# Optimization experiments

Measured on AMD Instinct MI355X. Metric: run time of the kernel, lower is better.

Reference implementation:

```python
import jax, jax.numpy as jnp
from jax import lax
import numpy as np

D_MODEL = 1024
BATCH = 8
SEQ = 2048
DEPTH = 4

GRID_W = 64
CTX_LEN = 256
HEAD_DIM = 64
MIX_WIDTH = D_MODEL
A_HEADS = MIX_WIDTH // (2 * HEAD_DIM)
A_WIDTH = A_HEADS * HEAD_DIM
DECAY_LORA = 64
ICLR_LORA = 64
GATE_LORA = 128
B_HEADS = MIX_WIDTH // (2 * HEAD_DIM)
B_KV_HEADS = 2
WINDOW = 128
BLOCK = 128
C_HEADS = MIX_WIDTH // (2 * HEAD_DIM)
NA_KH = 8
NA_KW = 16
NA_QC = 16
NA_KC = 32
D_HEADS = MIX_WIDTH // (2 * HEAD_DIM)
D_KV_HEADS = 2
D_FF = 4 * D_MODEL
ROPE_BASE = 10000.0
NORM_EPS = 1e-6
GN_EPS = 64e-5
NEG_INF = -1e30
ATTN_SCALE = HEAD_DIM ** -0.5
N_EVEN = (DEPTH + 1) // 2
N_ODD = DEPTH // 2
A_IN = 3 * A_WIDTH + 2 * DECAY_LORA + 2 * ICLR_LORA + GATE_LORA
B_IN = (B_HEADS + 2 * B_KV_HEADS) * HEAD_DIM
C_IN = 3 * C_HEADS * HEAD_DIM
D_IN = (D_HEADS + 2 * D_KV_HEADS) * HEAD_DIM
EVEN_IN = A_IN + B_IN
ODD_IN = C_IN + D_IN
A_SPLITS = (A_WIDTH, 2 * A_WIDTH, 3 * A_WIDTH, 3 * A_WIDTH + 2 * DECAY_LORA,
            3 * A_WIDTH + 2 * DECAY_LORA + 2 * ICLR_LORA)


def rms_norm(x, g):
    xf = x.astype(jnp.float32)
    y = xf * lax.rsqrt(jnp.mean(xf * xf, axis=-1, keepdims=True) + NORM_EPS)
    return (y * g.astype(jnp.float32)).astype(x.dtype)


def modulate(h, gain, shift, scale):
    return rms_norm(h, gain) * (1 + scale) + shift


def sqrelu_mlp(u, w1, w2):
    return jnp.square(jax.nn.relu(u @ w1)) @ w2


def axial_angles(n_tok):
    t = jnp.arange(n_tok, dtype=jnp.int32)
    n_freq = HEAD_DIM // 4
    inv_freq = ROPE_BASE ** (-jnp.arange(n_freq, dtype=jnp.float32) / n_freq)
    row = (t // GRID_W).astype(jnp.float32)[:, None] * inv_freq
    col = (t % GRID_W).astype(jnp.float32)[:, None] * inv_freq
    return row, col


def _rotate(x, ang):
    f = ang.shape[-1]
    cos = jnp.cos(ang)[None, :, None, :]
    sin = jnp.sin(ang)[None, :, None, :]
    x1 = x[..., :f].astype(jnp.float32)
    x2 = x[..., f:].astype(jnp.float32)
    return jnp.concatenate([x1 * cos - x2 * sin, x1 * sin + x2 * cos], axis=-1).astype(x.dtype)


def axial_rope(x, ang):
    half = HEAD_DIM // 2
    return jnp.concatenate([_rotate(x[..., :half], ang[0]), _rotate(x[..., half:], ang[1])], axis=-1)


def split_qkv(p, hq, hkv):
    bn, s, _ = p.shape
    q, k, v = jnp.split(p, [hq * HEAD_DIM, (hq + hkv) * HEAD_DIM], axis=-1)
    return (q.reshape(bn, s, hq, HEAD_DIM), k.reshape(bn, s, hkv, HEAD_DIM), v.reshape(bn, s, hkv, HEAD_DIM))


def softmax_with_sink(s, sink):
    sk = jnp.broadcast_to(sink.astype(jnp.float32)[:, :, None, None], s.shape[:-1] + (1,))
    return jax.nn.softmax(jnp.concatenate([s, sk], axis=-1), axis=-1)[..., :-1]


def context_attention(q, k, v, sink=None):
    bn, l, h, d = q.shape
    hkv = k.shape[2]
    qg = q.reshape(bn, l, hkv, h // hkv, d)
    s = jnp.einsum('blkgd,bckd->bkglc', qg, k).astype(jnp.float32) * ATTN_SCALE
    p = jax.nn.softmax(s, axis=-1) if sink is None else softmax_with_sink(s, sink)
    o = jnp.einsum('bkglc,bckd->blkgd', p.astype(v.dtype), v)
    return o.reshape(bn, l, h * d)


def centred_shift(p, mu_prev, mu_next):
    prev = jnp.pad(p, ((0, 0), (1, 0), (0, 0)))[:, :-1]
    nxt = jnp.pad(p, ((0, 0), (0, 1), (0, 0)))[:, 1:]
    return p + mu_prev * (prev - p) + mu_next * (nxt - p)


def rwkv7_prepare(pa, prm):
    p = centred_shift(pa, prm['mu_prev'], prm['mu_next']).astype(jnp.float32)
    bn, s, _ = p.shape
    r, k, v, wl, al, gl = jnp.split(p, A_SPLITS, axis=-1)
    wl = wl.reshape(bn, s, 2, DECAY_LORA)
    al = al.reshape(bn, s, 2, ICLR_LORA)
    w_raw = prm['w0'] + jnp.einsum('bsdl,dlc->bsdc', jnp.tanh(wl), prm['w2'])
    decay = jnp.exp(-jnp.exp(-jax.nn.softplus(-w_raw) - 0.5))
    iclr = jax.nn.sigmoid(prm['a0'] + jnp.einsum('bsdl,dlc->bsdc', al, prm['a2']))
    g = jax.nn.sigmoid(gl) @ prm['g2']
    kk = (k * prm['k_k']).reshape(bn, s, A_HEADS, HEAD_DIM)
    kk = kk / jnp.maximum(jnp.sqrt(jnp.sum(kk * kk, axis=-1, keepdims=True)), 1e-12)
    k_dir = k[:, :, None, :] * (1 + (iclr - 1) * prm['k_a'])
    heads = lambda t: t.reshape(t.shape[:-1] + (A_HEADS, HEAD_DIM))
    return dict(r=heads(r), v=heads(v), g=g, kk=kk, k=heads(k_dir), w=heads(decay), a=heads(iclr))


def rwkv7_scan(f, d, s0, reverse):
    def step(state, inp):
        r_t, w_t, k_t, v_t, kk_t, a_t = inp
        sa = jnp.einsum('bhvk,bhk->bhv', state, -kk_t)
        state = (state * w_t[:, :, None, :] + sa[..., None] * (kk_t * a_t)[:, :, None, :]
                 + v_t[..., None] * k_t[:, :, None, :])
        return state, jnp.einsum('bhvk,bhk->bhv', state, r_t)
    seq = (f['r'], f['w'][:, :, d], f['k'][:, :, d], f['v'], f['kk'], f['a'][:, :, d])
    xs = tuple(jnp.moveaxis(t, 1, 0) for t in seq)
    s_last, ys = lax.scan(step, s0, xs, reverse=reverse)
    return s_last, jnp.moveaxis(ys, 0, 1)


def rwkv7_output(f, y, prm, dtype):
    bn, s = y.shape[:2]
    mu = jnp.mean(y, axis=-1, keepdims=True)
    var = jnp.mean(jnp.square(y - mu), axis=-1, keepdims=True)
    yn = ((y - mu) * lax.rsqrt(var + GN_EPS)).reshape(bn, s, A_WIDTH) * prm['gn_w'] + prm['gn_b']
    bonus = jnp.sum(f['r'][:, :, None] * f['k'] * prm['r_k'], axis=(2, 4))
    yn = yn + (bonus[..., None] * f['v']).reshape(bn, s, A_WIDTH)
    return (yn * f['g']).astype(dtype)


def rwkv7_mixer(pa_ctx, pa_lat, prm, need_ctx):
    fc = rwkv7_prepare(pa_ctx, prm)
    fl = rwkv7_prepare(pa_lat, prm)
    zero = jnp.zeros((pa_lat.shape[0], A_HEADS, HEAD_DIM, HEAD_DIM), jnp.float32)
    s_cf, yc_f = rwkv7_scan(fc, 0, zero, False)
    _, yl_f = rwkv7_scan(fl, 0, s_cf, False)
    s_cb, yc_b = rwkv7_scan(fc, 1, zero, True)
    _, yl_b = rwkv7_scan(fl, 1, s_cb, True)
    out_lat = rwkv7_output(fl, yl_f + yl_b, prm, pa_lat.dtype)
    out_ctx = rwkv7_output(fc, yc_f + yc_b, prm, pa_ctx.dtype) if need_ctx else None
    return out_lat, out_ctx


def banded_window_attention(q, k, v, k_ctx, v_ctx, sink):
    bn, s, h, d = q.shape
    hkv = k.shape[2]
    nb = s // BLOCK
    qb = q.reshape(bn, nb, BLOCK, hkv, h // hkv, d)

    def band(t):
        tp = jnp.pad(t, ((0, 0), (BLOCK, BLOCK), (0, 0), (0, 0)))
        return jnp.concatenate([tp[:, j * BLOCK: j * BLOCK + s].reshape(bn, nb, BLOCK, hkv, d)
                                for j in range(3)], axis=2)
    kb, vb = band(k), band(v)
    qi = np.arange(BLOCK)[:, None]
    kj = np.arange(3 * BLOCK)[None, :]
    kpos = (np.arange(nb) * BLOCK)[:, None, None] - BLOCK + kj[None]
    ok = (np.abs(kj - BLOCK - qi) <= WINDOW)[None] & (kpos >= 0) & (kpos < s)
    s_lat = jnp.einsum('bnqkgd,bnjkd->bnkgqj', qb, kb).astype(jnp.float32) * ATTN_SCALE
    s_lat = jnp.where(ok[None, :, None, None], s_lat, NEG_INF)
    s_ctx = jnp.einsum('bnqkgd,bckd->bnkgqc', qb, k_ctx).astype(jnp.float32) * ATTN_SCALE
    p = softmax_with_sink(jnp.concatenate([s_lat, s_ctx], axis=-1), sink)
    p_lat, p_ctx = p[..., :3 * BLOCK].astype(v.dtype), p[..., 3 * BLOCK:].astype(v.dtype)
    o = (jnp.einsum('bnkgqj,bnjkd->bnqkgd', p_lat, vb)
         + jnp.einsum('bnkgqc,bckd->bnqkgd', p_ctx, v_ctx))
    return o.reshape(bn, s, h * d)


def neighbourhood_tables(rows):
    kh = min(NA_KH, rows)
    r = np.arange(rows)
    row_idx = np.clip(r - kh // 2, 0, rows - kh)[:, None] + np.arange(kh)[None, :]
    dr = row_idx - r[:, None] + NA_KH - 1
    ncb = GRID_W // NA_QC
    q_col = np.arange(ncb)[:, None] * NA_QC + np.arange(NA_QC)[None, :]
    key_col = (np.clip(np.arange(ncb) * NA_QC - NA_KW // 2, 0, GRID_W - NA_KC)[:, None]
               + np.arange(NA_KC)[None, :])
    win_start = np.clip(q_col - NA_KW // 2, 0, GRID_W - NA_KW)[:, :, None]
    kc = key_col[:, None, :]
    col_ok = (kc >= win_start) & (kc < win_start + NA_KW)
    dc = np.clip(kc - q_col[:, :, None] + NA_KW - 1, 0, 2 * NA_KW - 2)
    return row_idx, dr, key_col, col_ok, dc


def neighbourhood_attention(q, k, v, k_ctx, v_ctx, rpb):
    bn, s, h, d = q.shape
    rows = s // GRID_W
    ncb = GRID_W // NA_QC
    row_idx, dr, key_col, col_ok, dc = neighbourhood_tables(rows)
    kh = row_idx.shape[1]

    def gather(t):
        return t.reshape(bn, rows, GRID_W, h, d)[:, row_idx][:, :, :, key_col]
    kg, vg = gather(k), gather(v)
    qg = q.reshape(bn, rows, ncb, NA_QC, h, d)
    s_lat = jnp.einsum('brmqhd,brtmjhd->brmhqtj', qg, kg).astype(jnp.float32) * ATTN_SCALE
    bias = rpb[:, dr[:, None, None, :, None], dc[None, :, :, None, :]]
    s_lat = s_lat + bias.transpose(1, 2, 0, 3, 4, 5).astype(jnp.float32)
    s_lat = jnp.where(col_ok[:, None, :, None, :], s_lat, NEG_INF)
    s_lat = s_lat.reshape(s_lat.shape[:-2] + (kh * NA_KC,))
    s_ctx = jnp.einsum('brmqhd,bchd->brmhqc', qg, k_ctx).astype(jnp.float32) * ATTN_SCALE
    p = jax.nn.softmax(jnp.concatenate([s_lat, s_ctx], axis=-1), axis=-1)
    p_lat = p[..., :kh * NA_KC].reshape(p.shape[:-1] + (kh, NA_KC)).astype(v.dtype)
    p_ctx = p[..., kh * NA_KC:].astype(v.dtype)
    o = (jnp.einsum('brmhqtj,brtmjhd->brmqhd', p_lat, vg)
         + jnp.einsum('brmhqc,bchd->brmqhd', p_ctx, v_ctx))
    return o.reshape(bn, s, h * d)


def global_block_attention(q, k, v, k_ctx, v_ctx):
    bn, s, h, d = q.shape
    hkv = k.shape[2]
    nb = s // BLOCK
    k_all = jnp.concatenate([k_ctx, k], axis=1)
    v_all = jnp.concatenate([v_ctx, v], axis=1)
    qb = q.reshape(bn, nb, BLOCK, hkv, h // hkv, d).transpose(1, 0, 2, 3, 4, 5)

    def one_block(qblk):
# ... rest of the reference not shown
```

## Files before the change

### kernel.hip

```cpp
#include <hip/hip_runtime.h>
#include <hip/hip_cooperative_groups.h>
#include <cstdio>
#include <cstdint>
namespace cg = cooperative_groups;

namespace pg8 {
#define PG8_LAS __attribute__((address_space(3)))
typedef unsigned short bf16_t;
typedef short bf16x8 __attribute__((ext_vector_type(8)));
typedef float f32x4 __attribute__((ext_vector_type(4)));
typedef unsigned u32x4 __attribute__((ext_vector_type(4)));
constexpr int BM = 256, BK = 64, HALF = 128, HTB = HALF * BK * 2  , STAGE_BYTES = 8 * HTB, NXCD = 8, WGM = 8;

__host__ __device__ __forceinline__ int lds_byte(int r, int c) { const int st = (r >> 4) * 2 + (c >> 5), rr = r & 15, cc = c & 31, ob = rr * 64 + cc * 2; return st * 1024 + (ob ^ (((ob >> 9) & 1) << 5)); }
__host__ __device__ __forceinline__ void stage_rc(int b, int& R, int& C) { const int st = b / 1024, sb = b % 1024, swz = sb ^ (((sb >> 9) & 1) << 5); R = (st >> 1) * 16 + swz / 64; C = (st & 1) * 32 + (swz % 64) / 2; }
__host__ __device__ __forceinline__ int perm32(int rho) { const int n = rho >> 4, i = rho & 15; return 8 * (i >> 2) + 4 * n + (i & 3); }

struct Unit { int pm, pn; };
struct Gemm { const bf16_t* A; const bf16_t* Bt; int M, N, K, lda; };

struct StaticOrder {
    int nM, nN, nwg, G, c;
    __host__ __device__ void init(int M, int N, int G_, int c_) { nM = M / BM; nN = N / BM; nwg = nM * nN; G = G_; c = c_; }
    __host__ __device__ bool next(int i, Unit& u) const {
// ... 603 lines not shown
        else row = (size_t)ML + b * CTXL + (j - 257);
        kp = QKVB + row * 768 + 512 + kvh * 64; vp = kp + 128; return true;
    }
};
struct KfC {
    const bf16_t* P; const float* rpb; int b, r, c, h; bool ctxq;
    __device__ __forceinline__ bool operator()(int j, const bf16_t*& kp, const bf16_t*& vp, float& bias) const {
        size_t row; bias = 0.f;
        if (ctxq) row = (size_t)ML + b * CTXL + j;
        else if (j < 128) {
            const int i = j >> 4, jj = j & 15;
            const int kr = min(max(r - 4, 0), 24) + i, kc = min(max(c - 8, 0), 48) + jj;
            const int dr = kr - r + 7, dc = min(max(kc - c + 15, 0), 30);
            bias = rpb[(h * 15 + dr) * 31 + dc];
            row = (size_t)b * SEQ + kr * 64 + kc;
        } else row = (size_t)ML + b * CTXL + (j - 128);
        kp = P + row * NPO + 512 + h * 64; vp = kp + 512; return true;
    }
};
struct KfD {
    const bf16_t* P; int b, kvh; bool ctxq;
    __device__ __forceinline__ bool operator()(int j, const bf16_t*& kp, const bf16_t*& vp, float& bias) const {
        bias = 0.f; const size_t row = (j < CTXL) ? (size_t)ML + b * CTXL + j : (size_t)b * SEQ + (j - CTXL);
        kp = P + row * NPO + 2048 + kvh * 64; vp = kp + 128; return true;
    }
};

__device__ __forceinline__ void attnB_naive_phase(const AV& a, int j, bool need_ctx) {
    const int tid = otid(a), lane = tid & 63, wave = tid >> 6;
    const int gw = obid() * NWAVES + wave, NGW = gridDim.x * NWAVES;
    const bf16_t* QKVB = (const bf16_t*)(a.ws() + WS_QKVB); bf16_t* MIX = (bf16_t*)(a.ws() + WS_UMIX);
    const int rows = need_ctx ? MT : ML;
    for (int it = gw; it < rows * 8; it += NGW) {
        const int m = it >> 3, hq = it & 7;
        KfB kf; kf.QKVB = QKVB; kf.kvh = hq >> 2; kf.ctxq = m >= ML;
        if (m < ML) { kf.b = m >> 11; kf.t = m & (SEQ - 1); } else { kf.b = (m - ML) >> 8; kf.t = 0; }
        attn_naive_row(QKVB + (size_t)m * 768 + hq * 64, kf, kf.ctxq ? CTXL : 257 + CTXL, true, a.in(I_SINK)[j * 8 + hq], MIX + (size_t)m * 1024 + 512 + hq * 64, lane);
    }
}
__device__ __forceinline__ void attnCD_naive_phase(const AV& a, int j, bool need_ctx) {
    const int tid = otid(a), lane = tid & 63, wave = tid >> 6;
    const int gw = obid() * NWAVES + wave, NGW = gridDim.x * NWAVES;
    const bf16_t* P = (const bf16_t*)(a.ws() + WS_A); bf16_t* MIX = (bf16_t*)(a.ws() + WS_UMIX);
    const int rows = need_ctx ? MT : ML;
    for (int it = gw; it < rows * 16; it += NGW) {
        const int m = it >> 4, hh = it & 15;
        const bool ctxq = m >= ML; const int b = ctxq ? (m - ML) >> 8 : m >> 11; const int t = m & (SEQ - 1);
        if (hh < 8) {
            KfC kf; kf.P = P; kf.rpb = a.in(I_RPB) + (size_t)j * 8 * 15 * 31; kf.b = b; kf.r = t >> 6; kf.c = t & 63; kf.h = hh; kf.ctxq = ctxq;
            attn_naive_row(P + (size_t)m * NPO + hh * 64, kf, ctxq ? CTXL : 128 + CTXL, false, 0.f, MIX + (size_t)m * 1024 + hh * 64, lane);
        } else {
            const int hq = hh - 8;
            KfD kf; kf.P = P; kf.b = b; kf.kvh = hq >> 2; kf.ctxq = ctxq;
            attn_naive_row(P + (size_t)m * NPO + 1536 + hq * 64, kf, ctxq ? CTXL : CTXL + SEQ, false, 0.f, MIX + (size_t)m * 1024 + 512 + hq * 64, lane);
        }
    }
}


typedef short bf16x8_t __attribute__((ext_vector_type(8)));
typedef float f32x16_t __attribute__((ext_vector_type(16)));
typedef unsigned u32x4_t __attribute__((ext_vector_type(4)));
typedef unsigned u32x2_t __attribute__((ext_vector_type(2)));
constexpr int AK_PITCH = 144, AV_PITCH = 136, AV_OFF = 64 * AK_PITCH, ABUF = AV_OFF + 64 * AV_PITCH;
constexpr float ATT_SC = 0.125f * LOG2E, NEGBIG = -1e30f;
struct AttnSt { f32x16_t o0, o1; float m2, l; };
struct StageRegs { uint4 a, b; };

__device__ __forceinline__ void attn_load_tile(StageRegs& sr, const bf16_t* base, int pitch, int kcol, int vcol, int tid) {
    if (tid < 256) { const int key = tid >> 3, c = tid & 7; sr.a = *(const uint4*)(base + (size_t)key * pitch + kcol + c * 8); sr.b = *(const uint4*)(base + (size_t)(key + 32) * pitch + kcol + c * 8); }
    else { const int t2 = tid - 256, kp = t2 >> 3, c = t2 & 7; sr.a = *(const uint4*)(base + (size_t)(2 * kp) * pitch + vcol + c * 8); sr.b = *(const uint4*)(base + (size_t)(2 * kp + 1) * pitch + vcol + c * 8); }
}
__device__ __forceinline__ void attn_store_tile(const StageRegs& sr, LAS unsigned char* buf, int tid) {
    if (tid < 256) { const int key = tid >> 3, c = tid & 7; *(LAS u32x4_t*)(buf + key * AK_PITCH + c * 16) = (u32x4_t){sr.a.x, sr.a.y, sr.a.z, sr.a.w}; *(LAS u32x4_t*)(buf + (key + 32) * AK_PITCH + c * 16) = (u32x4_t){sr.b.x, sr.b.y, sr.b.z, sr.b.w}; }
    else {
        const int t2 = tid - 256, kp = t2 >> 3, c = t2 & 7; LAS unsigned char* vt = buf + AV_OFF + (8 * c) * AV_PITCH + kp * 4;
        const unsigned a[4] = {sr.a.x, sr.a.y, sr.a.z, sr.a.w}, b[4] = {sr.b.x, sr.b.y, sr.b.z, sr.b.w};
#pragma unroll
        for (int i = 0; i < 4; ++i) {
            *(LAS unsigned*)(vt + (2 * i) * AV_PITCH) = (a[i] & 0xffffu) | (b[i] << 16);
            *(LAS unsigned*)(vt + (2 * i + 1) * AV_PITCH) = (a[i] >> 16) | (b[i] & 0xffff0000u);
        }
    }
}
template <class SF> __device__ __forceinline__ void attn_subtile(AttnSt& st, const bf16x8_t (&qf)[4], LAS const unsigned char* buf, int koff, int lane, const SF& sf) {
    const int q = lane & 31, h = lane >> 5;
    f32x16_t s;
#pragma unroll
    for (int r = 0; r < 16; ++r) s[r] = 0.f;
    LAS const unsigned char* kp = buf + (koff + q) * AK_PITCH + h * 16;
#pragma unroll
    for (int ds = 0; ds < 4; ++ds) { const bf16x8_t kf = *(LAS const bf16x8_t*)(kp + ds * 32); s = __builtin_amdgcn_mfma_f32_32x32x16_bf16(kf, qf[ds], s, 0, 0, 0); }
    float tm = NEGBIG;
#pragma unroll
    for (int r = 0; r < 16; ++r) { const int key = koff + (r & 3) + 8 * (r >> 2) + 4 * h; s[r] = sf(s[r], key); tm = fmaxf(tm, s[r]); }
    tm = fmaxf(tm, __shfl_xor(tm, 32));
    const float mn = fmaxf(st.m2, tm), alpha = __builtin_amdgcn_exp2f(st.m2 - mn); st.m2 = mn;
    float ps = 0.f;
#pragma unroll
    for (int r = 0; r < 16; ++r) { s[r] = __builtin_amdgcn_exp2f(s[r] - mn); ps += s[r]; }
    st.l = st.l * alpha + ps;
    st.o0 = st.o0 * alpha; st.o1 = st.o1 * alpha;
    bf16x8_t pf[2];
#pragma unroll
    for (int k2 = 0; k2 < 2; ++k2) { uint4 w; w.x = pk2(s[8 * k2 + 0], s[8 * k2 + 1]); w.y = pk2(s[8 * k2 + 2], s[8 * k2 + 3]); w.z = pk2(s[8 * k2 + 4], s[8 * k2 + 5]); w.w = pk2(s[8 * k2 + 6], s[8 * k2 + 7]);
        pf[k2] = __builtin_bit_cast(bf16x8_t, w); }
    LAS const unsigned char* vp = buf + AV_OFF + q * AV_PITCH + (koff + 4 * h) * 2;
#pragma unroll
    for (int k2 = 0; k2 < 2; ++k2) {
        { const u32x2_t lo = *(LAS const u32x2_t*)(vp + k2 * 32), hi = *(LAS const u32x2_t*)(vp + k2 * 32 + 16); const u32x4_t w = {lo.x, lo.y, hi.x, hi.y};
          st.o0 = __builtin_amdgcn_mfma_f32_32x32x16_bf16(__builtin_bit_cast(bf16x8_t, w), pf[k2], st.o0, 0, 0, 0); }
        { const u32x2_t lo = *(LAS const u32x2_t*)(vp + 32 * AV_PITCH + k2 * 32), hi = *(LAS const u32x2_t*)(vp + 32 * AV_PITCH + k2 * 32 + 16); const u32x4_t w = {lo.x, lo.y, hi.x, hi.y};
          st.o1 = __builtin_amdgcn_mfma_f32_32x32x16_bf16(__builtin_bit_cast(bf16x8_t, w), pf[k2], st.o1, 0, 0, 0); }
    }
}
__device__ __forceinline__ void attn_init(AttnSt& st, bf16x8_t (&qf)[4], const bf16_t* qrow, int lane, bool has_sink, float sink) {
    const int h = lane >> 5;
#pragma unroll
    for (int ds = 0; ds < 4; ++ds) qf[ds] = *(const bf16x8_t*)(qrow + 16 * ds + 8 * h);
#pragma unroll
    for (int r = 0; r < 16; ++r) { st.o0[r] = 0.f; st.o1[r] = 0.f; }
    st.m2 = has_sink ? sink * LOG2E : NEGBIG; st.l = (has_sink && h == 0) ? 1.f : 0.f;
}
__device__ __forceinline__ void attn_finish(const AttnSt& st, bf16_t* orow, int lane) {
    const int h = lane >> 5;
    const float lt = st.l + __shfl_xor(st.l, 32), inv = 1.f / lt;
#pragma unroll
    for (int g = 0; g < 4; ++g) {
        uint2 w0, w1;
        w0.x = pk2(st.o0[4 * g] * inv, st.o0[4 * g + 1] * inv); w0.y = pk2(st.o0[4 * g + 2] * inv, st.o0[4 * g + 3] * inv);
        w1.x = pk2(st.o1[4 * g] * inv, st.o1[4 * g + 1] * inv); w1.y = pk2(st.o1[4 * g + 2] * inv, st.o1[4 * g + 3] * inv);
        *(uint2*)(orow + 8 * g + 4 * h) = w0; *(uint2*)(orow + 32 + 8 * g + 4 * h) = w1;
    }
}
struct SfPlain { __device__ __forceinline__ float operator()(float raw, int) const { return raw * ATT_SC; } };
struct SfWin { int rel;
    __device__ __forceinline__ float operator()(float raw, int key) const { const int dd = rel + key; return (dd >= -128 && dd <= 128) ? raw * ATT_SC : NEGBIG; } };
struct SfNat { LAS const float* rpb; int kc0, dr, wlo, qc; bool rowok;
    __device__ __forceinline__ float operator()(float raw, int key) const {
        const int kc = kc0 + key; const bool ok = rowok && kc >= wlo && kc < wlo + 16;
        const int dc = min(max(kc - qc + 15, 0), 30);
        return ok ? raw * ATT_SC + rpb[dr * 31 + dc] : NEGBIG; } };

template <class BaseOf, class Comp> __device__ __forceinline__ void attn_tiles(LAS unsigned char* lds, int NT, int pitch, int kcol, int vcol, int tid, const BaseOf& base_of, const Comp& comp) {
    StageRegs sr;
    attn_load_tile(sr, base_of(0), pitch, kcol, vcol, tid);
    attn_store_tile(sr, lds, tid);
    __syncthreads();
    for (int t = 0; t < NT; ++t) {
        if (t + 1 < NT) attn_load_tile(sr, base_of(t + 1), pitch, kcol, vcol, tid);
        comp(t, (LAS const unsigned char*)(lds + (t & 1) * ABUF));
        if (t + 1 < NT) attn_store_tile(sr, lds + ((t + 1) & 1) * ABUF, tid);
        __syncthreads();
    }
}

__device__ __forceinline__ void attnB_phase(const AV& a, LAS unsigned char* lds, int j, bool need_ctx) {
    const int tid = otid(a), lane = tid & 63, wave = tid >> 6;
    const bf16_t* QKVB = (const bf16_t*)(a.ws() + WS_QKVB); bf16_t* MIX = (bf16_t*)(a.ws() + WS_UMIX);
    const int nitems = 512 + (need_ctx ? 64 : 0);
    for (int it = obid(); it < nitems; it += gridDim.x) {
        const bool ctxq = it >= 512; const int i2 = ctxq ? it - 512 : it;
        const int b = ctxq ? (i2 >> 3) : (i2 >> 6), kvh = ctxq ? ((i2 >> 2) & 1) : ((i2 >> 5) & 1), qc = ctxq ? (i2 & 3) : (i2 & 31);
        const int hq = kvh * 4 + (wave >> 1), tq = qc * 64 + 32 * (wave & 1) + (lane & 31);
        const size_t m = ctxq ? (size_t)ML + b * CTXL + tq : (size_t)b * SEQ + tq;
        AttnSt st; bf16x8_t qf[4];
        attn_init(st, qf, QKVB + m * 768 + hq * 64, lane, true, a.in(I_SINK)[j * 8 + hq]);
        const int tb0 = max(qc - 2, 0), tb1 = min(qc + 2, 31);
        const int NT = ctxq ? 4 : 4 + (tb1 - tb0 + 1);
        const bf16_t* cbase = QKVB + ((size_t)ML + b * CTXL) * 768; const bf16_t* lbase = QKVB + (size_t)b * SEQ * 768;
        attn_tiles(lds, NT, 768, 512 + kvh * 64, 640 + kvh * 64, tid,
            [&](int t) { return t < 4 ? cbase + (size_t)t * 64 * 768 : lbase + (size_t)(tb0 + t - 4) * 64 * 768; },
            [&](int t, LAS const unsigned char* buf) {
                if (t < 4) { attn_subtile(st, qf, buf, 0, lane, SfPlain{}); attn_subtile(st, qf, buf, 32, lane, SfPlain{}); }
                else { const SfWin sf{(tb0 + t - 4) * 64 - tq}; attn_subtile(st, qf, buf, 0, lane, sf); attn_subtile(st, qf, buf, 32, lane, sf); }
            });
        attn_finish(st, MIX + m * 1024 + 512 + hq * 64, lane);
    }
}

__device__ __forceinline__ void attnCD_phase(const AV& a, LAS unsigned char* lds, int j, bool need_ctx) {
    const int tid = otid(a), lane = tid & 63, wave = tid >> 6;
    const bf16_t* P = (const bf16_t*)(a.ws() + WS_A); bf16_t* MIX = (bf16_t*)(a.ws() + WS_UMIX);
    LAS float* rpbs = (LAS float*)(lds + 2 * ABUF);
    const int nitems = 1024 + (need_ctx ? 128 : 0);
    for (int it = obid(); it < nitems; it += gridDim.x) {
        if (it < 512 || (it >= 1024 && it < 1088)) {
            const bool ctxq = it >= 1024; const int i2 = ctxq ? it - 1024 : it;
            const int b = ctxq ? (i2 >> 3) : (i2 >> 6), kvh = ctxq ? ((i2 >> 2) & 1) : ((i2 >> 5) & 1), qc = ctxq ? (i2 & 3) : (i2 & 31);
            const int hq = kvh * 4 + (wave >> 1), tq = qc * 64 + 32 * (wave & 1) + (lane & 31);
            const size_t m = ctxq ? (size_t)ML + b * CTXL + tq : (size_t)b * SEQ + tq;
            AttnSt st; bf16x8_t qf[4];
            attn_init(st, qf, P + m * NPO + 1536 + hq * 64, lane, false, 0.f);
            const int NT = ctxq ? 4 : 36;
            const bf16_t* cbase = P + ((size_t)ML + b * CTXL) * NPO; const bf16_t* lbase = P + (size_t)b * SEQ * NPO;
            attn_tiles(lds, NT, NPO, 2048 + kvh * 64, 2176 + kvh * 64, tid,
                [&](int t) { return t < 4 ? cbase + (size_t)t * 64 * NPO : lbase + (size_t)(t - 4) * 64 * NPO; },
                [&](int t, LAS const unsigned char* buf) { attn_subtile(st, qf, buf, 0, lane, SfPlain{}); attn_subtile(st, qf, buf, 32, lane, SfPlain{}); });
            attn_finish(st, MIX + m * 1024 + 512 + hq * 64, lane);
        } else if (it < 1024) {
            const int i2 = it - 512; const int b = i2 >> 6, h = (i2 >> 3) & 7, r0 = (i2 & 7) * 4;
            const float* rpb = a.in(I_RPB) + ((size_t)j * 8 + h) * 465;
            for (int i = tid; i < 465; i += NTHR) rpbs[i] = rpb[i] * LOG2E;
            const int q = lane & 31, rp = wave >> 2, mb = wave & 3;
            const int qr = r0 + 2 * rp + (q >> 4), qcol = 16 * mb + (q & 15), tq = qr * 64 + qcol;
            const size_t m = (size_t)b * SEQ + tq;
            AttnSt st; bf16x8_t qf[4];
            attn_init(st, qf, P + m * NPO + h * 64, lane, false, 0.f);
            const int krlo = min(max(r0 - 4, 0), 24), krhi = min(max(r0 + 3 - 4, 0), 24) + 7;
            const int NT = 4 + (krhi - krlo + 1);
            const int kc0 = min(max(16 * mb - 8, 0), 32);
            const int wrow = min(max(qr - 4, 0), 24), wlo = min(max(qcol - 8, 0), 48);
            const int ra = r0 + 2 * rp, ulo = min(max(ra - 4, 0), 24), uhi = min(max(ra + 1 - 4, 0), 24) + 7;
            const bf16_t* cbase = P + ((size_t)ML + b * CTXL) * NPO; const bf16_t* lbase = P + (size_t)b * SEQ * NPO;
            attn_tiles(lds, NT, NPO, 512 + h * 64, 1024 + h * 64, tid,
                [&](int t) { return t < 4 ? cbase + (size_t)t * 64 * NPO : lbase + (size_t)(krlo + t - 4) * 64 * NPO; },
                [&](int t, LAS const unsigned char* buf) {
                    if (t < 4) { attn_subtile(st, qf, buf, 0, lane, SfPlain{}); attn_subtile(st, qf, buf, 32, lane, SfPlain{}); }
                    else { const int kr = krlo + t - 4;
                        if (kr >= ulo && kr <= uhi) { const SfNat sf{rpbs, 0, kr - qr + 7, wlo, qcol, kr >= wrow && kr < wrow + 8}; attn_subtile(st, qf, buf, kc0, lane, sf); } }
                });
            attn_finish(st, MIX + m * 1024 + h * 64, lane);
        } else {
            const int i2 = it - 1088; const int b = i2 >> 3, h = i2 & 7;
            const int tq = 32 * wave + (lane & 31);
            const size_t m = (size_t)ML + b * CTXL + tq;
            AttnSt st; bf16x8_t qf[4];
            attn_init(st, qf, P + m * NPO + h * 64, lane, false, 0.f);
            const bf16_t* cbase = P + ((size_t)ML + b * CTXL) * NPO;
            attn_tiles(lds, 4, NPO, 512 + h * 64, 1024 + h * 64, tid,
                [&](int t) { return cbase + (size_t)t * 64 * NPO; },
                [&](int t, LAS const unsigned char* buf) { attn_subtile(st, qf, buf, 0, lane, SfPlain{}); attn_subtile(st, qf, buf, 32, lane, SfPlain{}); });
            attn_finish(st, MIX + m * 1024 + h * 64, lane);
        }
    }
}

constexpr int SC_TS = 32, SC_OPS = SC_TS * 5 * 64 * 4, SC_V = SC_TS * 32 * 4, SC_BUF = SC_OPS + SC_V, SC_YOFF = 2 * SC_BUF;
__device__ __forceinline__ float dpp_sum16(float v) {
    v += __builtin_bit_cast(float, __builtin_amdgcn_update_dpp(0, __builtin_bit_cast(int, v), 0xB1, 0xf, 0xf, true));
    v += __builtin_bit_cast(float, __builtin_amdgcn_update_dpp(0, __builtin_bit_cast(int, v), 0x4E, 0xf, 0xf, true));
    v += __builtin_bit_cast(float, __builtin_amdgcn_update_dpp(0, __builtin_bit_cast(int, v), 0x141, 0xf, 0xf, true));
    v += __builtin_bit_cast(float, __builtin_amdgcn_update_dpp(0, __builtin_bit_cast(int, v), 0x140, 0xf, 0xf, true));
    return v;
}
struct ScanRegs { uint2 r, k, kk, e, ai; unsigned v; };
__device__ __forceinline__ void scan_phase(const AV& a, LAS unsigned char* lds, int j) {
    const int tid = otid(a);
    const int st = tid >> 4, part = tid & 15;
    const bf16_t* RB = (const bf16_t*)(a.ws() + WS_B); const bf16_t* KB = RB + TOK512; const bf16_t* VB = RB + 2 * TOK512; const bf16_t* KKB = RB + 3 * TOK512;
    for (int it = obid(); it < 256; it += gridDim.x) {
        const int half = it & 1, cb = it >> 1, dir = cb & 1, h = (cb >> 1) & 7, b = cb >> 4;
        const bf16_t* LR = (const bf16_t*)(a.ws() + WS_A) + dir * 512 + h * 64 + 4 * part;
        float* Y = (float*)(a.ws() + WS_B + (dir ? B_Y1 : B_Y0));
        const f32x4 w0 = *(const f32x4*)(a.in(I_W0) + j * 1024 + dir * 512 + h * 64 + 4 * part), a0 = *(const f32x4*)(a.in(I_A0) + j * 1024 + dir * 512 + h * 64 + 4 * part),
                    ka = *(const f32x4*)(a.in(I_KA) + j * 512 + h * 64 + 4 * part);
        auto tok = [&](int ck, int s_) -> size_t {
            if (ck < 8) { const int t = 32 * ck + s_; return (size_t)ML + b * CTXL + (dir ? (CTXL - 1 - t) : t); }
            const int t = 32 * (ck - 8) + s_; return (size_t)b * SEQ + (dir ? (SEQ - 1 - t) : t); };
        auto gload = [&](ScanRegs& g, int ck) {
            const size_t m = tok(ck, st); const size_t o = m * 512 + h * 64 + 4 * part;
            g.r = *(const uint2*)(RB + o); g.k = *(const uint2*)(KB + o); g.kk = *(const uint2*)(KKB + o);
            g.e = *(const uint2*)(LR + m * NLR); g.ai = *(const uint2*)(LR + m * NLR + 1024);
            g.v = *(const unsigned*)(VB + m * 512 + h * 64 + 32 * half + 2 * part); };
        auto gstore = [&](const ScanRegs& g, LAS unsigned char* buf) {
            const f32x4 r = {bflo(g.r.x), bfhi(g.r.x), bflo(g.r.y), bfhi(g.r.y)}, k = {bflo(g.k.x), bfhi(g.k.x), bflo(g.k.y), bfhi(g.k.y)},
                        kk = {bflo(g.kk.x), bfhi(g.kk.x), bflo(g.kk.y), bfhi(g.kk.y)};
            f32x4 e = {bflo(g.e.x), bfhi(g.e.x), bflo(g.e.y), bfhi(g.e.y)}, ai = {bflo(g.ai.x), bfhi(g.ai.x), bflo(g.ai.y), bfhi(g.ai.y)};
            f32x4 w, bb, kd;
#pragma unroll
            for (int i = 0; i < 4; ++i) { const float ee = 0.60653065971263342f * sigmoidf_(e[i] + w0[i]); const float aa = sigmoidf_(ai[i] + a0[i]);
                w[i] = __expf(-ee); bb[i] = kk[i] * aa; kd[i] = k[i] * (1.f + (aa - 1.f) * ka[i]); }
            LAS float* op = (LAS float*)(buf + st * 1280) + 4 * part;
            *(LAS f32x4*)(op) = kk; *(LAS f32x4*)(op + 64) = w; *(LAS f32x4*)(op + 128) = bb; *(LAS f32x4*)(op + 192) = kd; *(LAS f32x4*)(op + 256) = r;
            LAS float* vp = (LAS float*)(buf + SC_OPS) + st * 32 + 2 * part; vp[0] = bflo(g.v); vp[1] = bfhi(g.v); };
        ScanRegs g; gload(g, 0); gstore(g, lds);
        __syncthreads();
        f32x4 S = {0.f, 0.f, 0.f, 0.f};
        LAS float* ybuf = (LAS float*)(lds + SC_YOFF);
        for (int ck = 0; ck < 72; ++ck) {
            if (ck + 1 < 72) gload(g, ck + 1);
            LAS const unsigned char* buf = lds + (ck & 1) * SC_BUF;
#pragma unroll 4
            for (int s_ = 0; s_ < SC_TS; ++s_) {
                LAS const float* op = (LAS const float*)(buf + s_ * 1280) + 4 * part;
                const f32x4 kk = *(LAS const f32x4*)(op), w = *(LAS const f32x4*)(op + 64), bb = *(LAS const f32x4*)(op + 128), kd = *(LAS const f32x4*)(op + 192), r = *(LAS const f32x4*)(op + 256);
                const float vv = ((LAS const float*)(buf + SC_OPS))[s_ * 32 + st];
                float d = (S[0] * kk[0] + S[1] * kk[1]) + (S[2] * kk[2] + S[3] * kk[3]);
                d = dpp_sum16(d);
                const float sa = -d;
                S = S * w + bb * sa + kd * vv;
                float y = (S[0] * r[0] + S[1] * r[1]) + (S[2] * r[2] + S[3] * r[3]);
                y = dpp_sum16(y);
                if (part == 0) ybuf[s_ * 32 + st] = y;
            }
            __syncthreads();
            if (ck + 1 < 72) gstore(g, lds + ((ck + 1) & 1) * SC_BUF);
            { const size_t m = tok(ck, st); const float y0 = ybuf[st * 32 + 2 * part], y1 = ybuf[st * 32 + 2 * part + 1];
              *(float2*)(Y + m * 512 + h * 64 + 32 * half + 2 * part) = make_float2(y0, y1); }
            __syncthreads();
        }
    }
}
enum { OP_SETUP = 0, OP_NORM0, OP_GEMM_IN, OP_PREP1, OP_GEMM_LORA, OP_SCAN, OP_RWKVOUT, OP_QKNORM, OP_ATTNCD, OP_GEMM_OUT, OP_NORM_H, OP_GEMM_FF1, OP_GEMM_FF2, OP_NORM_K };
__device__ __forceinline__ void decode_phase(int ph, int& layer, int& op) {
    if (ph < 2) { layer = 0; op = ph; return; }
    int r = ph - 2; layer = 0;
    if (r >= 10) { r -= 10; layer = 1; if (r >= 8) { r -= 8; layer = 2; if (r >= 10) { r -= 10; layer = 3; } } }
    if ((layer & 1) == 0) { const int t[10] = {OP_GEMM_IN, OP_PREP1, OP_GEMM_LORA, OP_SCAN, OP_RWKVOUT, OP_GEMM_OUT, OP_NORM_H, OP_GEMM_FF1, OP_GEMM_FF2, OP_NORM_K}; op = OP_GEMM_IN;
#pragma unroll
        for (int q = 0; q < 10; ++q) if (r == q) op = t[q]; }
    else { const int t[8] = {OP_GEMM_IN, OP_QKNORM, OP_ATTNCD, OP_GEMM_OUT, OP_NORM_H, OP_GEMM_FF1, OP_GEMM_FF2, OP_NORM_K}; op = OP_GEMM_IN;
#pragma unroll
        for (int q = 0; q < 8; ++q) if (r == q) op = t[q]; }
}
__global__ void __launch_bounds__(NTHR, 2) trunk_fwd(Args a_) {
    extern __shared__ __attribute__((aligned(16))) unsigned char lds_raw[];
    LAS unsigned char* lds = (LAS unsigned char*)lds_raw;
    cg::grid_group grid = cg::this_grid();
    const int lo = a_.ph_lo, hi = a_.ph_hi;
    const int wv_ = __builtin_amdgcn_readfirstlane((int)threadIdx.x >> 6);
    const int G = gridDim.x;
    for (int ph = lo; ph < hi; ++ph) {
        int z_; asm volatile("s_mov_b32 %0, 0" : "=s"(z_)); const AV a{a_, z_, wv_};
        int layer, op; decode_phase(ph, layer, op);
        const bool even = (layer & 1) == 0; const int j = layer >> 1; const bool need_ctx = layer < 3;
        const int Mrows = need_ctx ? MT : ML;
        float* MOD = (float*)(a.ws() + WS_MOD); const float* modl = MOD + (size_t)layer * 9 * 6144;
        bf16_t* UMIX = (bf16_t*)(a.ws() + WS_UMIX);
        if (op == OP_SETUP) { mod_phase(a, lds); rope_phase(a); wconv_phase(a, lds, 0); }
        else if (op == OP_NORM0 || op == OP_NORM_H || op == OP_NORM_K) {
            NormJob jb;
            if (op == OP_NORM0) { jb.rows = MT; jb.o_src = nullptr; jb.gate = nullptr; jb.gpost = nullptr; jb.h_in_input = true; jb.write_h = false;
                jb.shift = MOD + 0 * 1024; jb.scale = MOD + 1 * 1024; jb.gpre = a.in(I_GPREMIX); }
            else if (op == OP_NORM_H) { jb.rows = Mrows; jb.o_src = (const float*)(a.ws() + WS_A); jb.gate = modl + 2 * 1024; jb.gpost = a.in(I_GPOSTMIX) + layer * D;
                jb.h_in_input = (layer == 0); jb.write_h = true; jb.shift = modl + 3 * 1024; jb.scale = modl + 4 * 1024; jb.gpre = a.in(I_GPREFF) + layer * D; }
            else { jb.rows = Mrows; jb.o_src = (const float*)(a.ws() + WS_O2); jb.gate = modl + 5 * 1024; jb.gpost = a.in(I_GPOSTFF) + layer * D; jb.h_in_input = false; jb.write_h = true;
                if (layer < 3) { const float* modn = modl + 9 * 6144; jb.shift = modn + 0 * 1024; jb.scale = modn + 1 * 1024; jb.gpre = a.in(I_GPREMIX) + (layer + 1) * D; }
                else { jb.shift = nullptr; jb.scale = nullptr; jb.gpre = nullptr; } }
            norm_phase(a, jb);
            if (op == OP_NORM_K && layer < 3) wconv_phase(a, lds, layer + 1);
        }
        else if (op == OP_GEMM_IN || op == OP_GEMM_LORA || op == OP_GEMM_FF1) {
            pg8::Gemm g; bf16_t* O; int ldc;
            if (op == OP_GEMM_IN) { const int NP = even ? NPE : NPO; g = pg8::Gemm{UMIX, (const bf16_t*)(a.ws() + WS_W + W_IN), MT, NP, D, D}; O = (bf16_t*)(a.ws() + WS_A); ldc = NP; }
            else if (op == OP_GEMM_LORA) { g = pg8::Gemm{UMIX, (const bf16_t*)(a.ws() + WS_W + W_L), MT, NLR, 384, 1024}; O = (bf16_t*)(a.ws() + WS_A); ldc = NLR; }
            else { g = pg8::Gemm{UMIX, (const bf16_t*)(a.ws() + WS_W + W_1), Mrows, FF, D, D}; O = (bf16_t*)(a.ws() + WS_A); ldc = FF; }
            pg8::StaticOrder S; S.init(g.M, g.N, G, obid());
            pg8::EpiBf16 E{O, ldc, op == OP_GEMM_FF1};
            pg8::gemm_phase<pg8::EpiBf16, pg8::StaticOrder, true, true>(lds, g, S, E, otid(a));
        }
        else if (op == OP_GEMM_OUT || op == OP_GEMM_FF2) {
            pg8::Gemm g; float* O;
            if (op == OP_GEMM_OUT) { g = pg8::Gemm{UMIX, (const bf16_t*)(a.ws() + WS_W + W_OUT), Mrows, D, D, D}; O = (float*)(a.ws() + WS_A); }
            else { g = pg8::Gemm{(const bf16_t*)(a.ws() + WS_A), (const bf16_t*)(a.ws() + WS_W + W_2), Mrows, D, FF, FF}; O = (float*)(a.ws() + WS_O2); }
            pg8::StaticOrder S; S.init(g.M, g.N, G, obid());
            pg8::EpiF32 E{O, D};
            pg8::gemm_phase<pg8::EpiF32, pg8::StaticOrder, true, true>(lds, g, S, E, otid(a));
        }
        else if (op == OP_PREP1) prep1_phase(a, j);
        else if (op == OP_SCAN) { scan_phase(a, lds, j); attnB_phase(a, lds, j, need_ctx); }
        else if (op == OP_RWKVOUT) rwkv_out_phase(a, j);
        else if (op == OP_QKNORM) qknorm_phase(a, j);
        else if (op == OP_ATTNCD) attnCD_phase(a, lds, j, need_ctx);
        if (ph + 1 < hi) grid.sync();
    }
}

#ifndef N_LAUNCH_MODE
#define N_LAUNCH_MODE 1
#endif
extern "C" void kernel_launch(void* const* d_in, const int* in_sizes, int n_in, void* d_out, int out_size, void* d_ws, size_t ws_size, hipStream_t stream) {
    static int grid = 0;
    if (grid == 0) {
        if (n_in != N_IN || out_size != ML * D || ws_size < WS_END) { fprintf(stderr, "kernel_launch: unexpected shapes (n_in %d out %d ws %zu need %zu)\n", n_in, out_size, ws_size, (size_t)WS_END); grid = -1; return; }
        int dev = 0, cus = 0, per_cu = 0;
        (void)hipGetDevice(&dev); (void)hipDeviceGetAttribute(&cus, hipDeviceAttributeMultiprocessorCount, dev);
        (void)hipFuncSetAttribute((const void*)trunk_fwd, hipFuncAttributeMaxDynamicSharedMemorySize, LDS_BYTES);
        (void)hipOccupancyMaxActiveBlocksPerMultiprocessor(&per_cu, (const void*)trunk_fwd, NTHR, LDS_BYTES);
        if (per_cu < 1) per_cu = 1;
        grid = cus;
        fprintf(stderr, "kernel_launch: cus %d per_cu %d grid %d ws %zu\n", cus, per_cu, grid, ws_size);
    }
    if (grid < 0) return;
    Args a{};
    for (int i = 0; i < N_IN; ++i) a.in[i] = (const float*)d_in[i];
    a.out = (float*)d_out; a.ws = (unsigned char*)d_ws;
#if N_LAUNCH_MODE == 1
    a.ph_lo = 0; a.ph_hi = NPH;
    void* args[] = {&a};
    hipError_t e = hipLaunchCooperativeKernel((const void*)trunk_fwd, dim3(grid), dim3(NTHR), args, LDS_BYTES, stream);
    if (e != hipSuccess) fprintf(stderr, "cooperative launch failed: %s\n", hipGetErrorString(e));
#else
    for (int p = 0; p < NPH; ++p) { a.ph_lo = p; a.ph_hi = p + 1; hipLaunchKernelGGL(trunk_fwd, dim3(grid), dim3(NTHR), LDS_BYTES, stream, a); }
#endif
}
```

Measured before the change: 5.240 ms.

## Replace cooperative grid.sync with a hierarchical per-XCD atomic barrier

New measurement: 4.491 ms. -14.3%, faster.

```diff
diff --git a/kernel.hip b/kernel.hip
--- a/kernel.hip
+++ b/kernel.hip
@@ -929,6 +929,75 @@
         }
     }
 }
+
+#define XB_TMO      128
+#define XB_XCNT(j)  (256  + 64 * (j))
+#define XB_XSUB(j)  (1280 + 64 * (j))
+#define XB_XGEN(j)  (2304 + 64 * (j))
+#define XB_TOP      3328
+#define XB_TOPGEN   3392
+#define XCD_BAR_WORDS 3456
+#define XB_SPIN_CAP (1u << 18)
+
+__device__ __forceinline__ unsigned xb_ld(unsigned* p)              { return __hip_atomic_load(p, __ATOMIC_RELAXED, __HIP_MEMORY_SCOPE_AGENT); }
+__device__ __forceinline__ unsigned xb_add(unsigned* p, unsigned v) { return __hip_atomic_fetch_add(p, v, __ATOMIC_RELAXED, __HIP_MEMORY_SCOPE_AGENT); }
+__device__ __forceinline__ unsigned xb_xcc_id() { return (unsigned)__builtin_amdgcn_s_getreg((3 << 11) | 20) & 0xFu; }
+#define XB_SPIN(cond, bar) do { unsigned _sp = 0; while (cond) { __builtin_amdgcn_s_sleep(1); \
+    if ((++_sp & 255u) == 0u) { if (xb_ld(&(bar)[XB_TMO])) break; if (_sp > XB_SPIN_CAP) { atomicAdd(&(bar)[XB_TMO], 1u); break; } } } } while (0)
+
+struct XcdBarrier {
+    unsigned* bar; unsigned x;
+    volatile LAS unsigned* st;
+};
+
+__device__ __forceinline__ XcdBarrier xcd_barrier_post(unsigned* bar, volatile LAS unsigned* st, int tid) {
+    XcdBarrier b; b.bar = bar; b.x = xb_xcc_id(); b.st = st;
+    if (tid == 0) (void)xb_add(&bar[XB_XCNT(b.x)], 1u);
+    return b;
+}
+__device__ __forceinline__ void xcd_barrier_complete(unsigned* bar, unsigned x, unsigned& nloc, unsigned& nx) {
+    const unsigned G = gridDim.x * gridDim.y * gridDim.z;
+    unsigned sum, cnt, mine, sp = 0u;
+    for (;;) {
+        sum = 0u; cnt = 0u; mine = 0u;
+#pragma unroll
+        for (unsigned j = 0; j < 16; ++j) { const unsigned c = xb_ld(&bar[XB_XCNT(j)]); sum += c; cnt += (c > 0u) ? 1u : 0u; mine = (j == x) ? c : mine; }
+        if (sum == G) break;
+        __builtin_amdgcn_s_sleep(1);
+        if ((++sp & 255u) == 0u) { if (xb_ld(&bar[XB_TMO])) break; if (sp > XB_SPIN_CAP) { atomicAdd(&bar[XB_TMO], 1u); break; } }
+    }
+    nloc = mine > 0u ? mine : 1u; nx = cnt > 0u ? cnt : 1u;
+}
+
+__device__ __forceinline__ void xcd_barrier(const XcdBarrier& b, int tid) {
+    asm volatile("s_waitcnt vmcnt(0)" ::: "memory");
+    __syncthreads();
+    if (tid == 0) {
+        unsigned* bar = b.bar;
+        __builtin_amdgcn_s_waitcnt(0);
+        unsigned nloc = b.st[0], nx = b.st[1];
+        if (nloc == 0u) { xcd_barrier_complete(bar, b.x, nloc, nx); b.st[0] = nloc; b.st[1] = nx; }
+        const unsigned old = xb_add(&bar[XB_XSUB(b.x)], 1u);
+        const unsigned gen = old / nloc;
+        if (old + 1u == (gen + 1u) * nloc) {
+            __builtin_amdgcn_fence(__ATOMIC_RELEASE, "agent");
+            asm volatile("s_waitcnt vmcnt(0)" ::: "memory");
+            const unsigned og = xb_add(&bar[XB_TOP], 1u);
+            const unsigned tg = og / nx;
+            if (og + 1u == (tg + 1u) * nx) xb_add(&bar[XB_TOPGEN], 1u);
+            else XB_SPIN(xb_ld(&bar[XB_TOPGEN]) == tg, bar);
+            __builtin_amdgcn_fence(__ATOMIC_ACQUIRE, "agent");
+            xb_add(&bar[XB_XGEN(b.x)], 1u);
+            asm volatile("s_waitcnt vmcnt(0)" ::: "memory");
+        } else {
+            XB_SPIN(xb_ld(&bar[XB_XGEN(b.x)]) == gen, bar);
+            __builtin_amdgcn_fence(__ATOMIC_ACQUIRE, "agent");
+            asm volatile("s_waitcnt vmcnt(0)" ::: "memory");
+        }
+    }
+    __syncthreads();
+}
+
 enum { OP_SETUP = 0, OP_NORM0, OP_GEMM_IN, OP_PREP1, OP_GEMM_LORA, OP_SCAN, OP_RWKVOUT, OP_QKNORM, OP_ATTNCD, OP_GEMM_OUT, OP_NORM_H, OP_GEMM_FF1, OP_GEMM_FF2, OP_NORM_K };
 __device__ __forceinline__ void decode_phase(int ph, int& layer, int& op) {
     if (ph < 2) { layer = 0; op = ph; return; }
@@ -941,6 +1010,11 @@
 #pragma unroll
         for (int q = 0; q < 8; ++q) if (r == q) op = t[q]; }
 }
+#ifndef PROBE_MASK
+#define PROBE_MASK 0
+#define PROBE_REP 1
+#define PROBE_XSYNC 0
+#endif
 __global__ void __launch_bounds__(NTHR, 2) trunk_fwd(Args a_) {
     extern __shared__ __attribute__((aligned(16))) unsigned char lds_raw[];
     LAS unsigned char* lds = (LAS unsigned char*)lds_raw;
@@ -948,6 +1022,10 @@
     const int lo = a_.ph_lo, hi = a_.ph_hi;
     const int wv_ = __builtin_amdgcn_readfirstlane((int)threadIdx.x >> 6);
     const int G = gridDim.x;
+    volatile LAS unsigned* bst = (volatile LAS unsigned*)(lds + LDS_BYTES - 64);
+    if ((int)threadIdx.x < 16) bst[threadIdx.x] = 0u;
+    __syncthreads();
+    XcdBarrier xbar = xcd_barrier_post((unsigned*)a_.ws, bst, (int)threadIdx.x);
     for (int ph = lo; ph < hi; ++ph) {
         int z_; asm volatile("s_mov_b32 %0, 0" : "=s"(z_)); const AV a{a_, z_, wv_};
         int layer, op; decode_phase(ph, layer, op);
@@ -955,6 +1033,8 @@
         const int Mrows = need_ctx ? MT : ML;
         float* MOD = (float*)(a.ws() + WS_MOD); const float* modl = MOD + (size_t)layer * 9 * 6144;
         bf16_t* UMIX = (bf16_t*)(a.ws() + WS_UMIX);
+        const int reps = ((PROBE_MASK >> op) & 1) ? PROBE_REP : 1;
+        for (int rep = 0; rep < reps; ++rep) {
         if (op == OP_SETUP) { mod_phase(a, lds); rope_phase(a); wconv_phase(a, lds, 0); }
         else if (op == OP_NORM0 || op == OP_NORM_H || op == OP_NORM_K) {
             NormJob jb;
@@ -990,7 +1070,12 @@
         else if (op == OP_RWKVOUT) rwkv_out_phase(a, j);
         else if (op == OP_QKNORM) qknorm_phase(a, j);
         else if (op == OP_ATTNCD) attnCD_phase(a, lds, j, need_ctx);
-        if (ph + 1 < hi) grid.sync();
+        }
+        if (ph + 1 < hi) {
+            if (ph == lo) grid.sync();
+            else xcd_barrier(xbar, otid(a));
+            for (int e_ = 0; e_ < PROBE_XSYNC; ++e_) xcd_barrier(xbar, otid(a));
+        }
     }
 }
 
@@ -1010,6 +1095,7 @@
         fprintf(stderr, "kernel_launch: cus %d per_cu %d grid %d ws %zu\n", cus, per_cu, grid, ws_size);
     }
     if (grid < 0) return;
+    (void)hipMemsetAsync(d_ws, 0, 16384, stream);
     Args a{};
     for (int i = 0; i < N_IN; ++i) a.in[i] = (const float*)d_in[i];
     a.out = (float*)d_out; a.ws = (unsigned char*)d_ws;
```
